# Optimization experiments

Measured on AMD Instinct MI355X. Metric: run time of the kernel, lower is better.

## Reference

```python
"""Four-layer hybrid bidirectional encoder trunk with interleaved token mixers.

Layer i uses mixer (i mod 3): A = windowed GQA (+-128) with per-head sink logit and ALiBi,
B = dense GQA with 2-D axial rotary positions over the token grid, C = LongNet-style
dilated sliding-window GQA (three (window, dilation) head groups merged by their softmax
denominators, with ALiBi). Every mixer is a Mamba-style widened branch: one combined input
projection yields q | k | v | gate columns, the attention output is multiplied by SiLU(gate)
and sent through one output projection. Pre-RMSNorm before each sub-layer, per-head QK RMSNorm
inside every attention. No separate channel mixer.

Inputs: x (BATCH, SEQ, D_MODEL) float32 plus per-layer parameters.
Output: (BATCH, SEQ, D_MODEL).
"""
import jax, jax.numpy as jnp
from jax import lax
import numpy as np

D_MODEL = 1024
BATCH = 1
SEQ = 16384
DEPTH = 4

HEAD_DIM = 64
N_MIXERS = 3
NORM_EPS = 1e-6
GRID_W = 64
A_HEADS = 16
A_KV = 4
A_G = A_HEADS // A_KV
A_WINDOW = 128
A_BLOCK = 128
B_HEADS = 16
B_KV = 4
B_G = B_HEADS // B_KV
B_BLOCK = 128
ROPE_THETA = 10000.0
C_GROUPS = ((128, 1), (512, 4), (2048, 16))
C_NGROUPS = len(C_GROUPS)
C_HEADS_PER_GROUP = 8
C_KV = 2
C_G = C_HEADS_PER_GROUP // C_KV
C_HEADS = C_NGROUPS * C_HEADS_PER_GROUP
C_BLOCK = max(w // d // 2 for w, d in C_GROUPS)

A_QW = A_HEADS * HEAD_DIM
A_KVW = A_KV * HEAD_DIM
A_OUT = A_QW
B_QW = B_HEADS * HEAD_DIM
B_KVW = B_KV * HEAD_DIM
B_OUT = B_QW
C_QW = C_HEADS * HEAD_DIM
C_KVW = C_NGROUPS * C_KV * HEAD_DIM
C_OUT = C_HEADS_PER_GROUP * HEAD_DIM
IN_WIDTH = (A_QW + 2 * A_KVW + A_OUT, B_QW + 2 * B_KVW + B_OUT, C_QW + 2 * C_KVW + C_OUT)
OUT_WIDTH = (A_OUT, B_OUT, C_OUT)


def rms_norm(x, gain):
    xf = x.astype(jnp.float32)
    y = xf * lax.rsqrt(jnp.mean(xf * xf, axis=-1, keepdims=True) + NORM_EPS)
    return (y * gain.astype(jnp.float32)).astype(x.dtype)


def alibi_slopes(n):
    return jnp.asarray(2.0 ** (-8.0 * np.arange(1, n + 1) / n), dtype=jnp.float32)


def banded_attention(q, k, v, half, block, slopes, dist_scale, sink, length):
    """Bidirectional local attention |u - u'| <= half, in banded blocks.
    q: (N, L, KV, G, Dh); k, v: (N, L, KV, Dh); L multiple of block, block >= half.
    slopes: (KV, G); ALiBi bias -slope * dist_scale * |u - u'|; sink: (KV, G) or None.
    Keys at positions >= length are masked. Returns out (N, L, KV, G, Dh) and
    log softmax denominator (N, L, KV, G) in float32."""
    n, L, kvh, g, dh = q.shape
    nb = L // block
    qb = q.reshape(n, nb, block, kvh, g, dh).astype(jnp.float32)

    def windows(t):
        tp = jnp.pad(t, ((0, 0), (block, block), (0, 0), (0, 0))).reshape(n, nb + 2, block, kvh, dh)
        return jnp.concatenate([tp[:, :-2], tp[:, 1:-1], tp[:, 2:]], axis=2).astype(jnp.float32)

    kw, vw = windows(k), windows(v)
    s = jnp.einsum("nbqkgd,nbckd->nbkgqc", qb, kw) * (dh ** -0.5)
    a = jnp.arange(block)[:, None]
    c = jnp.arange(3 * block)[None, :]
    rel = c - block - a
    kpos = jnp.arange(nb)[:, None, None] * block - block + c
    valid = (jnp.abs(rel) <= half) & (((kpos >= 0) & (kpos < length)) | (rel == 0))
    bias = -(slopes * dist_scale)[:, :, None, None] * jnp.abs(rel).astype(jnp.float32)
    s = jnp.where(valid[None, :, None, None], s + bias, -jnp.inf)
    m = jnp.max(s, axis=-1, keepdims=True)
    if sink is not None:
        sk = sink.astype(jnp.float32)[:, :, None, None]
        m = jnp.maximum(m, sk)
    p = jnp.exp(s - m)
    den = jnp.sum(p, axis=-1, keepdims=True)
    if sink is not None:
        den = den + jnp.exp(sk - m)
    o = jnp.einsum("nbkgqc,nbckd->nbqkgd", p / den, vw).reshape(n, L, kvh, g, dh)
    lse = jnp.moveaxis((m + jnp.log(den))[..., 0], 4, 2).reshape(n, L, kvh, g)
    return o.astype(q.dtype), lse


def mixer_a(h, w_in, q_gain, k_gain, sink, w_out):
    """Windowed (+-A_WINDOW) GQA with per-head sink logit, QK-norm, ALiBi, SiLU gate."""
    B, S, _ = h.shape
    q, k, v, gate = jnp.split(h @ w_in, [A_QW, A_QW + A_KVW, A_QW + 2 * A_KVW], axis=-1)
    q = rms_norm(q.reshape(B, S, A_KV, A_G, HEAD_DIM), q_gain)
    k = rms_norm(k.reshape(B, S, A_KV, HEAD_DIM), k_gain)
    v = v.reshape(B, S, A_KV, HEAD_DIM)
    slopes = alibi_slopes(A_HEADS).reshape(A_KV, A_G)
    o, _ = banded_attention(q, k, v, A_WINDOW, A_BLOCK, slopes, 1.0, sink.reshape(A_KV, A_G), S)
    return (o.reshape(B, S, A_OUT) * jax.nn.silu(gate)) @ w_out


def axial_rope_tables(S):
    rows = S // GRID_W
    row = jnp.repeat(jnp.arange(rows), GRID_W).astype(jnp.float32)
    col = jnp.tile(jnp.arange(GRID_W), rows).astype(jnp.float32)
    axis_dim = HEAD_DIM // 2
    freqs = 1.0 / (ROPE_THETA ** (jnp.arange(0, axis_dim, 2, dtype=jnp.float32) / axis_dim))
    ang = jnp.concatenate([row[:, None] * freqs, col[:, None] * freqs], axis=-1)
    return jnp.cos(ang), jnp.sin(ang)


def apply_rope(x, cos, sin):
    xf = x.astype(jnp.float32).reshape(*x.shape[:-1], HEAD_DIM // 2, 2)
    x1, x2 = xf[..., 0], xf[..., 1]
    out = jnp.stack([x1 * cos - x2 * sin, x1 * sin + x2 * cos], axis=-1)
    return out.reshape(x.shape).astype(x.dtype)


def dense_block_attention(q, k, v):
    """Bidirectional full GQA, swept in B_BLOCK-query blocks. q: (B,S,KV,G,Dh); k,v: (B,S,KV,Dh)."""
    B, S, kvh, g, dh = q.shape
    nb = S // B_BLOCK
    qb = jnp.moveaxis(q.reshape(B, nb, B_BLOCK, kvh, g, dh), 1, 0)
    kf, vf = k.astype(jnp.float32), v.astype(jnp.float32)

    def one_block(qblk):
        s = jnp.einsum("bqkgd,bskd->bkgqs", qblk.astype(jnp.float32), kf) * (dh ** -0.5)
        return jnp.einsum("bkgqs,bskd->bqkgd", jax.nn.softmax(s, axis=-1), vf)

    o = lax.map(one_block, qb)
    return jnp.moveaxis(o, 0, 1).reshape(B, S, kvh, g, dh).astype(q.dtype)


def mixer_b(h, w_in, q_gain, k_gain, w_out):
    """Dense GQA with QK RMSNorm and 2-D axial rotary positions, SiLU gate."""
    B, S, _ = h.shape
    q, k, v, gate = jnp.split(h @ w_in, [B_QW, B_QW + B_KVW, B_QW + 2 * B_KVW], axis=-1)
    q = rms_norm(q.reshape(B, S, B_KV, B_G, HEAD_DIM), q_gain)
    k = rms_norm(k.reshape(B, S, B_KV, HEAD_DIM), k_gain)
    v = v.reshape(B, S, B_KV, HEAD_DIM)
    cos, sin = axial_rope_tables(S)
    q = apply_rope(q, cos[None, :, None, None, :], sin[None, :, None, None, :])
    k = apply_rope(k, cos[None, :, None, :], sin[None, :, None, :])
    o = dense_block_attention(q, k, v)
    return (o.reshape(B, S, B_OUT) * jax.nn.silu(gate)) @ w_out


def to_strided(t, dil, L, Lp):
    B = t.shape[0]
    rest = t.shape[2:]
    t = jnp.moveaxis(t.reshape(B, L, dil, *rest), 2, 1).reshape(B * dil, L, *rest)
    return jnp.pad(t, ((0, 0), (0, Lp - L)) + ((0, 0),) * len(rest))


def from_strided(t, B, dil, L):
    rest = t.shape[2:]
    t = t[:, :L].reshape(B, dil, L, *rest)
    return jnp.moveaxis(t, 1, 2).reshape(B, L * dil, *rest)


def mixer_c(h, w_in, q_gain, k_gain, w_out):
    """LongNet-style dilated sliding-window GQA, groups merged by softmax denominators, SiLU gate."""
    B, S, _ = h.shape
    q, k, v, gate = jnp.split(h @ w_in, [C_QW, C_QW + C_KVW, C_QW + 2 * C_KVW], axis=-1)
    q = rms_norm(q.reshape(B, S, C_NGROUPS, C_KV, C_G, HEAD_DIM), q_gain)
    k = rms_norm(k.reshape(B, S, C_NGROUPS, C_KV, HEAD_DIM), k_gain)
    v = v.reshape(B, S, C_NGROUPS, C_KV, HEAD_DIM)
    slopes = alibi_slopes(C_HEADS).reshape(C_NGROUPS, C_KV, C_G)
    outs, lses = [], []
    for gi, (window, dil) in enumerate(C_GROUPS):
        half = window // dil // 2
        L = S // dil
        Lp = -(-L // C_BLOCK) * C_BLOCK
        qg = to_strided(q[:, :, gi], dil, L, Lp)
        kg = to_strided(k[:, :, gi], dil, L, Lp)
        vg = to_strided(v[:, :, gi], dil, L, Lp)
        o, lse = banded_attention(qg, kg, vg, half, C_BLOCK, slopes[gi], float(dil), None, L)
        outs.append(from_strided(o, B, dil, L))
        lses.append(from_strided(lse, B, dil, L))
    w = jax.nn.softmax(jnp.stack(lses, axis=0), axis=0)
    o = jnp.sum(w[..., None] * jnp.stack(outs, axis=0).astype(jnp.float32), axis=0).astype(h.dtype)
    return (o.reshape(B, S, C_OUT) * jax.nn.silu(gate)) @ w_out


def setup_inputs(seed: int = 0) -> dict:
    key = jax.random.key(seed)
    keys = jax.random.split(key, 1 + 6 * DEPTH)
    out = {"x": jax.random.normal(keys[0], (BATCH, SEQ, D_MODEL), jnp.float32)}
    for i in range(DEPTH):
        kind = i % N_MIXERS
        k = keys[1 + 6 * i: 7 + 6 * i]
        in_w, out_w = IN_WIDTH[kind], OUT_WIDTH[kind]
        out[f"l{i}_norm"] = 1.0 + 0.02 * jax.random.normal(k[0], (D_MODEL,), jnp.float32)
        out[f"l{i}_w_in"] = jax.random.normal(k[1], (D_MODEL, in_w), jnp.float32) * D_MODEL ** -0.5
        out[f"l{i}_q_gain"] = 1.0 + 0.02 * jax.random.normal(k[2], (HEAD_DIM,), jnp.float32)
        out[f"l{i}_k_gain"] = 1.0 + 0.02 * jax.random.normal(k[3], (HEAD_DIM,), jnp.float32)
        if kind == 0:
            out[f"l{i}_sink"] = 0.5 * jax.random.normal(k[4], (A_HEADS,), jnp.float32)
        out[f"l{i}_w_out"] = jax.random.normal(k[5], (out_w, D_MODEL), jnp.float32) * out_w ** -0.5
    return out


def reference(x, l0_norm, l0_w_in, l0_q_gain, l0_k_gain, l0_sink, l0_w_out,
              l1_norm, l1_w_in, l1_q_gain, l1_k_gain, l1_w_out,
              l2_norm, l2_w_in, l2_q_gain, l2_k_gain, l2_w_out,
              l3_norm, l3_w_in, l3_q_gain, l3_k_gain, l3_sink, l3_w_out):
    mixers = (mixer_a, mixer_b, mixer_c)
    layers = (
        (l0_norm, (l0_w_in, l0_q_gain, l0_k_gain, l0_sink, l0_w_out)),
        (l1_norm, (l1_w_in, l1_q_gain, l1_k_gain, l1_w_out)),
        (l2_norm, (l2_w_in, l2_q_gain, l2_k_gain, l2_w_out)),
        (l3_norm, (l3_w_in, l3_q_gain, l3_k_gain, l3_sink, l3_w_out)),
    )
    for i in range(DEPTH):
        norm, params = layers[i]
        x = x + mixers[i % N_MIXERS](rms_norm(x, norm), *params)
    return x
```

## Files before the change

### kernel.hip

```cpp
#include <hip/hip_runtime.h>
#include <hip/hip_cooperative_groups.h>
#include <cstdio>
#ifndef PROBE_P3
#define PROBE_P3 0
#endif
#ifndef PROBE_P1
#define PROBE_P1 0
#endif
#ifndef PROBE_B
#define PROBE_B 0
#endif
#ifndef PROBE_AC
#define PROBE_AC 0
#endif
namespace cg = cooperative_groups;

typedef unsigned short bf16_t;
typedef short bf16x8 __attribute__((ext_vector_type(8)));
typedef float f32x16 __attribute__((ext_vector_type(16)));
typedef float f32x4 __attribute__((ext_vector_type(4)));
typedef float f32x2 __attribute__((ext_vector_type(2)));
typedef unsigned u32x4 __attribute__((ext_vector_type(4)));
typedef unsigned u32x2 __attribute__((ext_vector_type(2)));
typedef __bf16 bf2_t __attribute__((ext_vector_type(2)));
#define DI __device__ __forceinline__
#define MFMA32(a, b, c) __builtin_amdgcn_mfma_f32_32x32x16_bf16((a), (b), (c), 0, 0, 0)

constexpr int S = 16384, DM = 1024;
constexpr float EPS = 1e-6f;
constexpr float LOG2E = 1.4426950408889634f;

struct Params {
  const float* x;
  const float* norm[4]; const float* w_in[4]; const float* qg[4]; const float* kg[4]; const float* sink[4]; const float* w_out[4];
  float* out;
  bf16_t* wt_in[4]; bf16_t* wt_out[4];
  bf16_t* xb; float* rs;
  bf16_t* Q; bf16_t* K; bf16_t* Vt; bf16_t* SG; bf16_t* OG;
  f32x2* rope;
  unsigned char* wt8; unsigned char* xb8; unsigned char* wo8; unsigned char* og8;
  unsigned* bar; int use_cg; int pad0;
};

DI unsigned pk_bf16(float a, float b) { f32x2 v = {a, b}; bf2_t r = __builtin_convertvector(v, bf2_t); return __builtin_bit_cast(unsigned, r); }
DI int cvt4_fp8(float a, float b, float c, float d) { int w = __builtin_amdgcn_cvt_pk_fp8_f32(a, b, 0, false); return __builtin_amdgcn_cvt_pk_fp8_f32(c, d, w, true); }
DI int cvt4_bf8(float a, float b, float c, float d) { int w; asm volatile("" : "=v"(w)); w = __builtin_amdgcn_cvt_pk_bf8_f32(a, b, w, false); return __builtin_amdgcn_cvt_pk_bf8_f32(c, d, w, true); }
typedef __attribute__((address_space(3))) unsigned lds_u32;
typedef __attribute__((address_space(1))) const unsigned glb_u32;
DI void glds16(const void* g, char* l) { __builtin_amdgcn_global_load_lds((glb_u32*)g, (lds_u32*)l, 16, 0, 0); }
DI float bf_lo(unsigned w) { return __uint_as_float(w << 16); }
DI float bf_hi(unsigned w) { return __uint_as_float(w & 0xffff0000u); }
DI int nin_of(int kind) { return kind == 2 ? 2816 : 2560; }
DI int outw_of(int kind) { return kind == 2 ? 512 : 1024; }
DI int qw_of(int kind) { return kind == 2 ? 1536 : 1024; }
DI int kvw_of(int kind) { return kind == 2 ? 384 : 256; }
DI int lds_off(int row, int c) { return row * 128 + ((c ^ ((row >> 1) & 7)) << 4); }

struct TJob { const float* src; const float* gain; bf16_t* dst; unsigned char* dst8; int N, K, k0, n0; };
DI TJob tj_decode(const Params& p, int job, const int (&cum)[9]) {
  TJob j{};
#pragma unroll
  for (int l = 0; l < 4; ++l) {
    const int kind = l % 3;
    if (job >= cum[2 * l] && job < cum[2 * l + 1]) {
      const int q = job - cum[2 * l];
      j.src = p.w_in[l]; j.gain = p.norm[l]; j.dst = p.wt_in[l]; j.dst8 = l == 1 ? p.wt8 : nullptr; j.N = nin_of(kind); j.K = 1024; j.k0 = (q & 15) * 64; j.n0 = (q >> 4) * 64;
    } else if (job >= cum[2 * l + 1] && job < cum[2 * l + 2]) {
      const int q = job - cum[2 * l + 1], K = outw_of(kind), nkt = K / 64;
      j.src = p.w_out[l]; j.gain = nullptr; j.dst = p.wt_out[l]; j.dst8 = l == 1 ? p.wo8 : nullptr; j.N = 1024; j.K = K; j.k0 = (q % nkt) * 64; j.n0 = (q / nkt) * 64;
    }
  }
  return j;
}
DI void tj_load(const TJob& j, float (&v)[16], int tid) {
#pragma unroll
  for (int r = 0; r < 16; ++r) {
    const int kk = r * 4 + (tid >> 6), nn = tid & 63;
    v[r] = j.src[(size_t)(j.k0 + kk) * j.N + j.n0 + nn];
    if (j.gain) v[r] *= j.gain[j.k0 + kk];
  }
}
DI void tj_store(const TJob& j, const float (&v)[16], float* tile, int tid) {
#pragma unroll
  for (int r = 0; r < 16; ++r) tile[(r * 4 + (tid >> 6)) * 65 + (tid & 63)] = v[r];
  __syncthreads();
#pragma unroll
  for (int i = 0; i < 2; ++i) {
    const int nn = (tid >> 3) + 32 * i, kc = (tid & 7) * 8;
    u32x4 w;
    w.x = pk_bf16(tile[(kc + 0) * 65 + nn], tile[(kc + 1) * 65 + nn]);
    w.y = pk_bf16(tile[(kc + 2) * 65 + nn], tile[(kc + 3) * 65 + nn]);
    w.z = pk_bf16(tile[(kc + 4) * 65 + nn], tile[(kc + 5) * 65 + nn]);
    w.w = pk_bf16(tile[(kc + 6) * 65 + nn], tile[(kc + 7) * 65 + nn]);
    if (j.dst8) {
      u32x2 w8;
      w8.x = (unsigned)cvt4_fp8(32.f * tile[(kc + 0) * 65 + nn], 32.f * tile[(kc + 1) * 65 + nn], 32.f * tile[(kc + 2) * 65 + nn], 32.f * tile[(kc + 3) * 65 + nn]);
      w8.y = (unsigned)cvt4_fp8(32.f * tile[(kc + 4) * 65 + nn], 32.f * tile[(kc + 5) * 65 + nn], 32.f * tile[(kc + 6) * 65 + nn], 32.f * tile[(kc + 7) * 65 + nn]);
      *(u32x2*)(j.dst8 + (size_t)(j.n0 + nn) * 1024 + j.k0 + kc) = w8;
    } else {
      *(u32x4*)(j.dst + (size_t)(j.n0 + nn) * j.K + j.k0 + kc) = w;
    }
  }
  __syncthreads();
}

DI void phase0(const Params& p, char* lds) {
  int tid_ = threadIdx.x; asm volatile("" : "+v"(tid_));
  const int tid = tid_, G = gridDim.x, lane = tid & 63, wid = tid >> 6;
  float* tile = (float*)lds;
  int cum[9]; cum[0] = 0;
#pragma unroll
  for (int l = 0; l < 4; ++l) { const int kind = l % 3; cum[2 * l + 1] = cum[2 * l] + 16 * (nin_of(kind) / 64); cum[2 * l + 2] = cum[2 * l + 1] + (outw_of(kind) / 64) * 16; }
  const int total = cum[8];
  if ((int)blockIdx.x < total) {
    float va[16], vb[16];
    TJob ja = tj_decode(p, blockIdx.x, cum), jb{};
    tj_load(ja, va, tid);
    for (int job = blockIdx.x; job < total; job += 2 * G) {
      const bool hb = job + G < total, hc = job + 2 * G < total;
      if (hb) { jb = tj_decode(p, job + G, cum); tj_load(jb, vb, tid); }
      tj_store(ja, va, tile, tid);
      if (hc) { ja = tj_decode(p, job + 2 * G, cum); tj_load(ja, va, tid); }
      if (hb) tj_store(jb, vb, tile, tid);
    }
  }
  for (int r0 = blockIdx.x * 4 + wid; r0 < S; r0 += G * 16) {
    f32x4 v[4][4];
#pragma unroll
    for (int q = 0; q < 4; ++q) {
      const int r = r0 + q * G * 4;
      if (r < S) {
#pragma unroll
        for (int i = 0; i < 4; ++i) v[q][i] = *(const f32x4*)(p.x + (size_t)r * DM + i * 256 + lane * 4);
      }
    }
#pragma unroll
    for (int q = 0; q < 4; ++q) {
      const int r = r0 + q * G * 4;
      if (r < S) {
        float ss = 0.f;
#pragma unroll
        for (int i = 0; i < 4; ++i) {
          const f32x4 x4 = v[q][i];
          ss += x4.x * x4.x + x4.y * x4.y + x4.z * x4.z + x4.w * x4.w;
          u32x2 w; w.x = pk_bf16(x4.x, x4.y); w.y = pk_bf16(x4.z, x4.w);
          *(u32x2*)(p.xb + (size_t)r * DM + i * 256 + lane * 4) = w;
        }
#pragma unroll
        for (int o = 32; o >= 1; o >>= 1) ss += __shfl_xor(ss, o);
        if (lane == 0) p.rs[r] = ss;
        else if (lane < 4) p.rs[lane * S + r] = 0.f;
      }
// ... 196 lines not shown
        if (kind == 1) {
#pragma unroll
          for (int i = 0; i < 2; ++i)
#pragma unroll
            for (int r = 0; r < 16; ++r) {
              const int d = 32 * i + 8 * (r >> 2) + 4 * h + (r & 3);
              *(unsigned char*)(wl + d * 68 + j * 32 + l32) = (unsigned char)(__builtin_amdgcn_cvt_pk_fp8_f32(v[i][r], v[i][r], 0, false) & 0xff);
            }
        } else
#pragma unroll
        for (int i = 0; i < 2; ++i)
#pragma unroll
          for (int r = 0; r < 16; r += 2) {
            const unsigned w = pk_bf16(v[i][r], v[i][r + 1]);
            const int d = 32 * i + 8 * (r >> 2) + 4 * h + (r & 3);
            *(bf16_t*)(wl + d * 132 + (j * 32 + l32) * 2) = (bf16_t)(w & 0xffff);
            *(bf16_t*)(wl + (d + 1) * 132 + (j * 32 + l32) * 2) = (bf16_t)(w >> 16);
          }
      } else {
#pragma unroll
        for (int i = 0; i < 2; ++i)
#pragma unroll
          for (int g = 0; g < 4; ++g) {
            float s4[4];
#pragma unroll
            for (int e = 0; e < 4; ++e) { const float u = v[i][4 * g + e]; s4[e] = u * __builtin_amdgcn_rcpf(1.0f + __builtin_amdgcn_exp2f(-u * LOG2E)); }
            u32x2 w; w.x = pk_bf16(s4[0], s4[1]); w.y = pk_bf16(s4[2], s4[3]);
            *(u32x2*)(wl + (j * 32 + l32) * 144 + (32 * i + 8 * g + 4 * h) * 2) = w;
          }
      }
    }
    const int tb = t0 + wn * 64;
    if (kind == 1 && hb < nqh + 2 * nkh) {
      if (hb < nqh + nkh) {
      } else {
        unsigned char* vbase = (unsigned char*)p.Vt + ((size_t)(hb - nqh - nkh) * 256 + (tb >> 6)) * 4096;
#pragma unroll
        for (int ps = 0; ps < 4; ++ps) {
          const int id = ps * 64 + lane, d = id >> 2, cq = id & 3, hh = cq >> 1, mq = cq & 1;
          const char* src = wl + d * 68 + 32 * mq + 4 * hh;
          u32x4 val; val.x = *(const unsigned*)(src); val.y = *(const unsigned*)(src + 8); val.z = *(const unsigned*)(src + 16); val.w = *(const unsigned*)(src + 24);
          *(u32x4*)(vbase + d * 64 + 16 * cq) = val;
        }
      }
    } else if (hb >= nqh + nkh && hb < nqh + 2 * nkh) {
      const int slot = hb - nqh - nkh;
      const int dsh = kind == 2 ? 2 * (slot >> 1) : 0, dil = 1 << dsh;
      bf16_t* vbase = p.Vt + (size_t)slot * 64 * S;
#pragma unroll 4
      for (int ps = 0; ps < 16; ++ps) {
        const int u = ps * 64 + lane, d = u >> 4, m = u & 15, c = m & (dil - 1), kq = m >> dsh;
        const char* src = wl + d * 132 + (c + dil * 4 * kq) * 2;
        const unsigned a0 = *(const bf16_t*)(src), a1 = *(const bf16_t*)(src + dil * 2), a2 = *(const bf16_t*)(src + dil * 4), a3 = *(const bf16_t*)(src + dil * 6);
        u32x2 w; w.x = a0 | (a1 << 16); w.y = a2 | (a3 << 16);
        const int pi = (c << (14 - dsh)) + (tb >> dsh) + 4 * kq;
        const int lo = pi & 15, pos = (pi & ~15) | (lo & 3) | (((lo >> 2) & 1) << 3) | (((lo >> 3) & 1) << 2);
        *(u32x2*)(vbase + (size_t)(pos >> 6) * 4096 + d * 64 + (pos & 63)) = w;
      }
    } else {
      bf16_t* dbase; size_t pitch;
      if (hb < nqh) { dbase = p.Q + (size_t)tb * QW + hb * 64; pitch = QW; }
      else if (hb < nqh + nkh) { dbase = p.K + ((size_t)(hb - nqh) * S + tb) * 64; pitch = 64; }
      else { dbase = p.SG + (size_t)tb * OW + (hb - nqh - 2 * nkh) * 64; pitch = OW; }
#pragma unroll
      for (int ps = 0; ps < 8; ++ps) {
        const int row = ps * 8 + (lane >> 3), ch = lane & 7;
        const u32x4 val = *(const u32x4*)(wl + row * 144 + ch * 16);
        *(u32x4*)(dbase + (size_t)row * pitch + ch * 8) = val;
      }
    }
  }
}

DI void phase_outproj(const Params& p, int l, char* lds, bool dry = false) {
  const int kind = l % 3, OW = outw_of(kind);
  int tid_ = threadIdx.x; asm volatile("" : "+v"(tid_));
  const int tid = tid_, lane = tid & 63, wid = tid >> 6, wm = wid >> 1, wn = wid & 1, l32 = lane & 31, h = lane >> 5;
  const float* xres = l == 0 ? p.x : p.out;
  float* rsn = p.rs + (l + 1) * S;
  const int ntiles = 8 * (S / 128);
  for (int idx = blockIdx.x; idx < ntiles; idx += gridDim.x) {
    const int ti = idx >> 3, fi = idx & 7; int f0 = fi * 128, t0 = ti * 128;
    f32x16 acc[2][2];
    if (l == 1) gemm_tile<true>((const bf16_t*)p.wo8, (const bf16_t*)p.og8, 512, f0, t0, lds, acc);
    else gemm_tile<false>(p.wt_out[l], p.OG, OW, f0, t0, lds, acc);
    asm volatile("" : "+s"(t0), "+s"(f0));
    char* wl = lds + wid * 8704;
#pragma unroll
    for (int j = 0; j < 2; ++j) {
#pragma unroll
      for (int i = 0; i < 2; ++i)
#pragma unroll
        for (int g = 0; g < 4; ++g) {
          f32x4 a; a.x = acc[i][j][4 * g]; a.y = acc[i][j][4 * g + 1]; a.z = acc[i][j][4 * g + 2]; a.w = acc[i][j][4 * g + 3];
          *(f32x4*)(wl + l32 * 272 + (32 * i + 8 * g + 4 * h) * 4) = a;
        }
#pragma unroll
      for (int ps = 0; ps < 8; ++ps) {
        const int row = ps * 4 + (lane >> 4), ch = lane & 15;
        f32x4 a = *(const f32x4*)(wl + row * 272 + ch * 16);
        if (l == 1) { a.x *= (1.0f / 2048.0f); a.y *= (1.0f / 2048.0f); a.z *= (1.0f / 2048.0f); a.w *= (1.0f / 2048.0f); }
        const int t = t0 + wn * 64 + j * 32 + row;
        const size_t o = (size_t)t * DM + f0 + wm * 64 + ch * 4;
        f32x4 xv = *(const f32x4*)(xres + o);
        xv.x += a.x; xv.y += a.y; xv.z += a.z; xv.w += a.w;
        *(f32x4*)(p.out + o) = xv;
        if (l < 3) {
          if (l == 0) { *(int*)(p.xb8 + o) = cvt4_fp8(xv.x, xv.y, xv.z, xv.w); }
          else { u32x2 w; w.x = pk_bf16(xv.x, xv.y); w.y = pk_bf16(xv.z, xv.w); *(u32x2*)(p.xb + o) = w; }
          float ss = xv.x * xv.x + xv.y * xv.y + xv.z * xv.z + xv.w * xv.w;
          ss += __shfl_xor(ss, 1); ss += __shfl_xor(ss, 2); ss += __shfl_xor(ss, 4); ss += __shfl_xor(ss, 8);
          if (ch == 0 && !dry) atomicAdd(rsn + t, ss);
        }
      }
    }
  }
}

template <bool MASKED>
DI void attn_group(const bf16_t* __restrict__ Qp, int qld, const bf16_t* __restrict__ Kp, int kld, const bf16_t* __restrict__ Vtp,
                   int T0, int qs, int dsh, int W, float slope_c, float sc, float Mc, f32x16 (&oacc)[2], float& lsum, char* lds) {
  int tid_ = threadIdx.x; asm volatile("" : "+v"(tid_));
  const int tid = tid_, lane = tid & 63, wid = tid >> 6, l32 = lane & 31, h = lane >> 5;
  const int dil = 1 << dsh, L = S >> dsh, c_d = T0 & (dil - 1), U0 = T0 >> dsh;
  const int tq = T0 + qs * (wid * 32 + l32);
  const int tq_lo = T0 + qs * (wid * 32), tq_hi = tq_lo + qs * 31;
  bf16x8 qf[4];
#pragma unroll
  for (int kk = 0; kk < 4; ++kk) qf[kk] = *(const bf16x8*)(Qp + (size_t)tq * qld + 16 * kk + 8 * h);
  int Ub = 0, Ue = S;
  if (MASKED) {
    const int Wd = W >> dsh, lo = U0 - Wd, hi = U0 + (qs >> dsh) * 127 + Wd + 1;
    Ub = lo < 0 ? 0 : (lo & ~63);
    Ue = hi < L ? hi : L;
  }
  const int ntiles = (Ue - Ub + 63) >> 6;
  const int r0 = tid >> 3, c = tid & 7;
  const bf16_t* kg = Kp + (size_t)(c_d + dil * (Ub + r0)) * kld + c * 8;
  const size_t kstep32 = (size_t)(dil * 32) * kld, kstep64 = (size_t)(dil * 64) * kld;
  const bf16_t* vg = Vtp + (size_t)((c_d * L + Ub) >> 6) * 4096 + r0 * 64 + c * 8;
  u32x4 R0[4], R1[4];
  auto gload = [&](u32x4 (&R)[4], int t) {
#pragma unroll
    for (int i = 0; i < 2; ++i) { R[i] = *(const u32x4*)(kg + t * kstep64 + i * kstep32); R[2 + i] = *(const u32x4*)(vg + 2048 * i + (size_t)t * 4096); }
  };
  auto lstore = [&](const u32x4 (&R)[4], int buf) {
    char* d = lds + buf * 16384;
#pragma unroll
    for (int i = 0; i < 2; ++i) { const int off = lds_off(r0 + 32 * i, c); *(u32x4*)(d + off) = R[i]; *(u32x4*)(d + 8192 + off) = R[2 + i]; }
  };
  auto step = [&](int t, u32x4 (&Ra)[4], const u32x4 (&Rb)[4]) {
    if (t + 2 < ntiles) gload(Ra, t + 2);
    __builtin_amdgcn_sched_barrier(0);
    const int tile_tok0 = c_d + dil * (Ub + 64 * t);
    bool active = true;
    if (MASKED) active = !(tile_tok0 > tq_hi + W || tile_tok0 + dil * 63 < tq_lo - W);
    if (active) {
      const char* kb = lds + (t & 1) * 16384;
      const char* vb = kb + 8192;
      f32x16 sacc[2];
#pragma unroll
      for (int kt = 0; kt < 2; ++kt)
#pragma unroll
        for (int r = 0; r < 16; ++r) sacc[kt][r] = -Mc;
      bf16x8 kf[2][4];
#pragma unroll
      for (int kk = 0; kk < 4; ++kk)
#pragma unroll
        for (int kt = 0; kt < 2; ++kt) kf[kt][kk] = *(const bf16x8*)(kb + lds_off(32 * kt + l32, 2 * kk + h));
      __builtin_amdgcn_sched_barrier(0);
#pragma unroll
      for (int kk = 0; kk < 4; ++kk)
#pragma unroll
        for (int kt = 0; kt < 2; ++kt) sacc[kt] = MFMA32(kf[kt][kk], qf[kk], sacc[kt]);
      bf16x8 vf[4][2];
#pragma unroll
      for (int s = 0; s < 4; ++s)
#pragma unroll
        for (int i = 0; i < 2; ++i) vf[s][i] = *(const bf16x8*)(vb + lds_off(32 * i + l32, 2 * s + h));
      __builtin_amdgcn_sched_barrier(0);
      if (MASKED) {
        const float Wf = (float)W, ndil = -(float)dil;
        const float nd1 = __uint_as_float(__builtin_amdgcn_readfirstlane(__float_as_uint(ndil)));
        const float nd2 = __uint_as_float(__builtin_amdgcn_readfirstlane(__float_as_uint(2.f * ndil)));
// ... 123 lines not shown
    for (int s = 0; s < 2; ++s)
#pragma unroll
      for (int i = 0; i < 2; ++i) vf[s][i] = *(const bf16x8*)(lds + 8192 + lds_off(32 * i + l32, 2 * s + h));
  }
  int bcur = 0;
  auto tile = [&](int t, u32x4 (&Rload)[4], const u32x4 (&Rstore)[4]) {
    if (t + 3 < n) gload(Rload, t + 3);
    FENCE();
    const int bnext = bcur == 2 ? 0 : bcur + 1, bwr = bnext == 2 ? 0 : bnext + 1;
    const char* cur = lds + bcur * 16384;
    const char* nxt = lds + bnext * 16384;
    half(SA, SB, nxt, cur + 8192, 0);
    half(SB, SA, nxt + 4096, cur + 8192, 1);
    if (t + 2 < n) lstore(Rstore, bwr);
    bcur = bnext;
    __syncthreads();
  };
#pragma unroll 1
  for (int t = 0; t < n; t += 2) { tile(t, R1, R0); tile(t + 1, R0, R1); }
#pragma unroll
  for (int s = 0; s < 2; ++s)
#pragma unroll
    for (int i = 0; i < 2; ++i) oacc[i] = MFMA32(vf[s][i], pf[s], oacc[i]);
  lsum += ls0 + ls1;
}


template <bool SHIFTED>
DI void attn_dense_fp8(const unsigned char* __restrict__ Qp, const unsigned char* __restrict__ Kp, const unsigned char* __restrict__ Vp, int T0, float shift,
                       f32x16 (&oacc)[2], float& lsum, char* lds) {
  int tid_ = threadIdx.x; asm volatile("" : "+v"(tid_));
  const int tid = tid_, lane = tid & 63, wid = tid >> 6, l32 = lane & 31, h = lane >> 5;
  const int tq = T0 + wid * 32 + l32;
  const v8i qf = widen4(*(const u32x4*)(Qp + (size_t)tq * 32 + h * 16));
  const int lr = tid >> 2, lc = (tid & 3) ^ ((lr >> 2) & 3);
  const unsigned goff = (unsigned)(lr * 64 + lc * 16);
#define kg (Kp + goff)
#define vg (Vp + goff)
  constexpr int n = S / 64;
  const int kP = (wid & 1) * 64 + lane, krow = kP >> 1, kc = (kP & 1) ^ ((krow >> 3) & 1);
  const unsigned koff4 = (unsigned)(krow * 32 + kc * 16);
  int fo4[2];
#pragma unroll
  for (int x = 0; x < 2; ++x) fo4[x] = (32 * x + l32) * 32 + ((h ^ ((l32 >> 3) & 1)) << 4);
  int fo[2][2];
#pragma unroll
  for (int x = 0; x < 2; ++x) { fo[x][0] = off8(32 * x + l32, 2 * h); fo[x][1] = off8(32 * x + l32, 2 * h + 1); }
  f32x16 zs;
#pragma unroll
  for (int r = 0; r < 16; ++r) zs[r] = 0.f;
  f32x16 SA[2], SB[2];
  v8i kf[2], vf[2], pf;
  float ls0 = 0.f, ls1 = 0.f;
#define FENCE() __builtin_amdgcn_sched_barrier(0)
#define EXA(i) pa[i] = __builtin_amdgcn_exp2f(SHIFTED ? Sc[0][i] - shift : Sc[0][i])
#define EXB(i) pb[i] = __builtin_amdgcn_exp2f(SHIFTED ? Sc[1][i] - shift : Sc[1][i])
  auto tile = [&](const f32x16 (&Sc)[2], f32x16 (&Sn)[2], const char* k2, const char* v0) {
    float pa[16], pb[16];
    FENCE();
    Sn[0] = MFMA4(kf[0], qf, zs);
    EXA(0); EXA(1); EXA(2); EXA(3); EXA(4); EXA(5); EXA(6); EXA(7); EXA(8); EXA(9); EXA(10);                     FENCE();
    oacc[0] = MFMA8(vf[0], pf, oacc[0], 1);     kf[0] = widen4(*(const u32x4*)(k2 + fo4[0]));
    EXA(11); EXA(12); EXA(13); EXA(14); EXA(15); EXB(0); EXB(1); EXB(2); EXB(3); EXB(4); EXB(5);
    v8i pn;
#pragma unroll
    for (int w = 0; w < 4; ++w) pn[w] = cvt4_bf8(pa[4 * w], pa[4 * w + 1], pa[4 * w + 2], pa[4 * w + 3]);
#pragma unroll
    for (int r = 0; r < 16; r += 2) { ls0 += pa[r]; ls1 += pa[r + 1]; }
    asm volatile("" : "+v"(ls0), "+v"(ls1));                                                                    FENCE();
    Sn[1] = MFMA4(kf[1], qf, zs);               vf[0] = ld32(v0 + fo[0][0], v0 + fo[0][1]);
    EXB(6); EXB(7); EXB(8); EXB(9); EXB(10); EXB(11); EXB(12); EXB(13); EXB(14); EXB(15);                         FENCE();
    oacc[1] = MFMA8(vf[1], pf, oacc[1], 1);     kf[1] = widen4(*(const u32x4*)(k2 + fo4[1]));
    FENCE();
    vf[1] = ld32(v0 + fo[1][0], v0 + fo[1][1]);
#pragma unroll
    for (int w = 0; w < 4; ++w) pn[4 + w] = cvt4_bf8(pb[4 * w], pb[4 * w + 1], pb[4 * w + 2], pb[4 * w + 3]);
#pragma unroll
    for (int r = 0; r < 16; r += 2) { ls0 += pb[r]; ls1 += pb[r + 1]; }
    asm volatile("" : "+v"(ls0), "+v"(ls1));
    FENCE();
    pf = pn;
  };
  auto tbase = [&](int k) { return ((k >> 1) & 3) * 16384 + (k & 1) * 8192; };
  auto dmat = [&](int k) {
    char* d = lds + tbase(k);
    glds16(Vp + (size_t)k * 4096 + goff, d + 4096 + tid * 16);
    glds16(Kp + (size_t)k * 2048 + koff4, d + kP * 16);
  };
  dmat(0); dmat(1); dmat(2); dmat(3); dmat(4); dmat(5);
  asm volatile("s_waitcnt vmcnt(0)" ::: "memory");
  __builtin_amdgcn_s_barrier();
  {
    kf[0] = widen4(*(const u32x4*)(lds + fo4[0])); kf[1] = widen4(*(const u32x4*)(lds + fo4[1]));
    SA[0] = MFMA4(kf[0], qf, zs); SA[1] = MFMA4(kf[1], qf, zs);
    kf[0] = widen4(*(const u32x4*)(lds + 8192 + fo4[0])); kf[1] = widen4(*(const u32x4*)(lds + 8192 + fo4[1]));
    vf[0] = ld32(lds + 4096 + fo[0][0], lds + 4096 + fo[0][1]); vf[1] = ld32(lds + 4096 + fo[1][0], lds + 4096 + fo[1][1]);
#pragma unroll
    for (int w = 0; w < 8; ++w) pf[w] = 0;
  }
#pragma unroll 1
  for (int t8 = 0; t8 < n; t8 += 8) {
#pragma unroll
    for (int u = 0; u < 4; ++u) {
      const int t = t8 + 2 * u;
      const bool more = t + 6 < n;
      if (more) {
        char* d = lds + ((u + 3) & 3) * 16384;
        glds16(Vp + (size_t)(t + 6) * 4096 + goff, d + 4096 + tid * 16);
        glds16(Vp + (size_t)(t + 7) * 4096 + goff, d + 8192 + 4096 + tid * 16);
        glds16(Kp + (size_t)(t + 6) * 2048 + koff4, d + kP * 16); glds16(Kp + (size_t)(t + 7) * 2048 + koff4, d + 8192 + kP * 16);
      }
      tile(SA, SB, lds + ((u + 1) & 3) * 16384, lds + u * 16384 + 4096);
      tile(SB, SA, lds + ((u + 1) & 3) * 16384 + 8192, lds + u * 16384 + 8192 + 4096);
      if (more) asm volatile("s_waitcnt vmcnt(4) lgkmcnt(0)" ::: "memory");
      else asm volatile("s_waitcnt vmcnt(0) lgkmcnt(0)" ::: "memory");
      __builtin_amdgcn_s_barrier();
    }
  }
  oacc[0] = MFMA8(vf[0], pf, oacc[0], 1);
  oacc[1] = MFMA8(vf[1], pf, oacc[1], 1);
  lsum += ls0 + ls1;
#undef EXA
#undef EXB
#undef kg
#undef vg
}

DI float gain_bound(const float* qg, const float* kg) {
  float a = 0.f, b = 0.f;
  for (int i = 0; i < 64; ++i) { a = fmaxf(a, fabsf(qg[i])); b = fmaxf(b, fabsf(kg[i])); }
  return 8.0f * a * b;
}

template <bool F8>
DI void attn_store(const Params& p, const f32x16 (&oacc)[2], float ltot, int t, int OW, int ocol) {
  const int h = (threadIdx.x & 63) >> 5;
  const float inv = (F8 ? 64.0f : 1.0f) / ltot;
#pragma unroll
  for (int i = 0; i < 2; ++i)
#pragma unroll
    for (int g = 0; g < 4; ++g) {
      const size_t o = (size_t)t * OW + ocol + 32 * i + 8 * g + 4 * h;
      const u32x2 sg = *(const u32x2*)(p.SG + o);
      u32x2 w;
      w.x = pk_bf16(oacc[i][4 * g] * inv * bf_lo(sg.x), oacc[i][4 * g + 1] * inv * bf_hi(sg.x));
      w.y = pk_bf16(oacc[i][4 * g + 2] * inv * bf_lo(sg.y), oacc[i][4 * g + 3] * inv * bf_hi(sg.y));
      if (F8) *(int*)(p.og8 + o) = cvt4_fp8(oacc[i][4 * g] * inv * bf_lo(sg.x), oacc[i][4 * g + 1] * inv * bf_hi(sg.x), oacc[i][4 * g + 2] * inv * bf_lo(sg.y), oacc[i][4 * g + 3] * inv * bf_hi(sg.y));
      else *(u32x2*)(p.OG + o) = w;
    }
}

DI void phase_attn(const Params& p, int l, char* lds) {
  const int kind = l % 3;
  const int tid = threadIdx.x, lane = tid & 63, wid = tid >> 6, l32 = lane & 31;
  const float bound = gain_bound(p.qg[l], p.kg[l]);
  const float sc = 0.125f * LOG2E;
  if (kind == 0) {
    for (int idx = blockIdx.x; idx < 16 * 128; idx += gridDim.x) {
      const int head = idx & 15, qt = idx >> 4, T0 = qt * 128;
      const float sk = p.sink[l][head], M = fmaxf(bound, sk);
      const float slope = exp2f(-0.5f * (float)(head + 1));
      f32x16 oacc[2]; float lsum = 0.f;
#pragma unroll
      for (int i = 0; i < 2; ++i)
#pragma unroll
        for (int r = 0; r < 16; ++r) oacc[i][r] = 0.f;
      attn_group<true>(p.Q + head * 64, 1024, p.K + (size_t)(head >> 2) * S * 64, 64, p.Vt + (size_t)(head >> 2) * 64 * S, T0, 1, 0, 128, slope * LOG2E, sc, M * LOG2E, oacc, lsum, lds);
      float ltot = lsum + __shfl_xor(lsum, 32);
      ltot += __builtin_amdgcn_exp2f((sk - M) * LOG2E);
      attn_store<false>(p, oacc, ltot, T0 + wid * 32 + l32, 1024, head * 64);
    }
  } else if (kind == 1) {
    for (int idx = blockIdx.x; idx < 16 * 128; idx += gridDim.x) {
      const int kvh = (idx & 7) >> 1, rest = ((idx >> 3) << 1) | (idx & 1), head = kvh * 4 + (rest & 3), qt = rest >> 2, T0 = qt * 128;
      f32x16 oacc[2]; float lsum = 0.f;
#pragma unroll
      for (int i = 0; i < 2; ++i)
#pragma unroll
        for (int r = 0; r < 16; ++r) oacc[i][r] = 0.f;
      const float Mc = bound * LOG2E;
      if (Mc > 14.f) attn_dense_fp8<true>((const unsigned char*)p.Q + (size_t)head * S * 32, (const unsigned char*)p.K + (size_t)kvh * S * 32, (const unsigned char*)p.Vt + (size_t)kvh * 64 * S, T0, Mc - 14.f, oacc, lsum, lds);
      else attn_dense_fp8<false>((const unsigned char*)p.Q + (size_t)head * S * 32, (const unsigned char*)p.K + (size_t)kvh * S * 32, (const unsigned char*)p.Vt + (size_t)kvh * 64 * S, T0, 0.f, oacc, lsum, lds);
      const float ltot = lsum + __shfl_xor(lsum, 32);
      attn_store<true>(p, oacc, ltot, T0 + wid * 32 + l32, 1024, head * 64);
    }
  } else {
    for (int idx = blockIdx.x; idx < 8 * 128; idx += gridDim.x) {
      const int slot = idx & 7, set = idx >> 3, T0 = (set >> 4) * 2048 + (set & 15);
      f32x16 oacc[2]; float lsum = 0.f;
#pragma unroll
      for (int i = 0; i < 2; ++i)
#pragma unroll
        for (int r = 0; r < 16; ++r) oacc[i][r] = 0.f;
      for (int gi = 0; gi < 3; ++gi) {
        const int head = gi * 8 + slot, kvs = gi * 2 + (slot >> 2), dsh = 2 * gi, W = 64 << dsh;
        const float slope = exp2f(-8.0f * (float)(head + 1) / 24.0f);
        attn_group<true>(p.Q + head * 64, 1536, p.K + (size_t)kvs * S * 64, 64, p.Vt + (size_t)kvs * 64 * S, T0, 16, dsh, W, slope * LOG2E, sc, bound * LOG2E, oacc, lsum, lds);
      }
      const float ltot = lsum + __shfl_xor(lsum, 32);
      attn_store<false>(p, oacc, ltot, T0 + 16 * (wid * 32 + l32), 512, slot * 64);
    }
  }
}


#define XB_TMO      128
#define XB_XCNT(j)  (256  + 64 * (j))
#define XB_XSUB(j)  (1280 + 64 * (j))
#define XB_XGEN(j)  (2304 + 64 * (j))
#define XB_TOP      3328
#define XB_TOPGEN   3392
#define XCD_BAR_WORDS 3456
#define XB_SPIN_CAP (1u << 18)
DI unsigned xb_ld(unsigned* p) { return __hip_atomic_load(p, __ATOMIC_RELAXED, __HIP_MEMORY_SCOPE_AGENT); }
DI unsigned xb_add(unsigned* p, unsigned v) { return __hip_atomic_fetch_add(p, v, __ATOMIC_RELAXED, __HIP_MEMORY_SCOPE_AGENT); }
DI unsigned xb_xcc_id() { return (unsigned)__builtin_amdgcn_s_getreg((3 << 11) | 20) & 0xFu; }
#define XB_SPIN(cond, bar) do { unsigned _sp = 0; while (cond) { __builtin_amdgcn_s_sleep(1); \
    if ((++_sp & 255u) == 0u) { if (xb_ld(&(bar)[XB_TMO])) break; if (_sp > XB_SPIN_CAP) { atomicAdd(&(bar)[XB_TMO], 1u); break; } } } } while (0)
struct XcdBarrier { unsigned* bar; unsigned x; unsigned nloc, nx; };
DI XcdBarrier xcd_barrier_post(unsigned* bar) {
  XcdBarrier b; b.bar = bar; b.x = xb_xcc_id(); b.nloc = 0u; b.nx = 0u;
  if (threadIdx.x == 0) (void)xb_add(&bar[XB_XCNT(b.x)], 1u);
  return b;
}
DI void xcd_barrier_complete(unsigned* bar, unsigned x, unsigned& nloc, unsigned& nx) {
  const unsigned G = gridDim.x;
  unsigned sum, cnt, mine, sp = 0u;
  for (;;) {
    sum = 0u; cnt = 0u; mine = 0u;
#pragma unroll
    for (unsigned j = 0; j < 16; ++j) { const unsigned c = xb_ld(&bar[XB_XCNT(j)]); sum += c; cnt += (c > 0u) ? 1u : 0u; mine = (j == x) ? c : mine; }
    if (sum == G) break;
    __builtin_amdgcn_s_sleep(1);
    if ((++sp & 255u) == 0u) { if (xb_ld(&bar[XB_TMO])) break; if (sp > XB_SPIN_CAP) { atomicAdd(&bar[XB_TMO], 1u); break; } }
  }
  nloc = mine > 0u ? mine : 1u; nx = cnt > 0u ? cnt : 1u;
}
DI void xcd_barrier(XcdBarrier& b) {
  asm volatile("s_waitcnt vmcnt(0)" ::: "memory");
  if (b.nloc == 0u) {
    unsigned nl, nxx;
    xcd_barrier_complete(b.bar, b.x, nl, nxx);
    b.nloc = __builtin_amdgcn_readfirstlane(nl); b.nx = __builtin_amdgcn_readfirstlane(nxx);
  }
  __syncthreads();
  if (threadIdx.x == 0) {
    unsigned* bar = b.bar;
    __builtin_amdgcn_s_waitcnt(0);
    const unsigned nloc = b.nloc, nx = b.nx;
    const unsigned old = xb_add(&bar[XB_XSUB(b.x)], 1u);
    const unsigned gen = old / nloc;
    if (old + 1u == (gen + 1u) * nloc) {
      __builtin_amdgcn_fence(__ATOMIC_RELEASE, "agent");
      asm volatile("s_waitcnt vmcnt(0)" ::: "memory");
      const unsigned og = xb_add(&bar[XB_TOP], 1u);
      const unsigned tg = og / nx;
      if (og + 1u == (tg + 1u) * nx) xb_add(&bar[XB_TOPGEN], 1u);
      else XB_SPIN(xb_ld(&bar[XB_TOPGEN]) == tg, bar);
      __builtin_amdgcn_fence(__ATOMIC_ACQUIRE, "agent");
      xb_add(&bar[XB_XGEN(b.x)], 1u);
      asm volatile("s_waitcnt vmcnt(0)" ::: "memory");
    } else {
      XB_SPIN(xb_ld(&bar[XB_XGEN(b.x)]) == gen, bar);
      __builtin_amdgcn_fence(__ATOMIC_ACQUIRE, "agent");
      asm volatile("s_waitcnt vmcnt(0)" ::: "memory");
    }
  }
  __syncthreads();
}

__global__ void __launch_bounds__(256, 2) mega(Params p) {
  __shared__ __attribute__((aligned(16))) char lds[65536];
  cg::grid_group grid = cg::this_grid();
  XcdBarrier xb = xcd_barrier_post(p.bar);
#define GRID_SYNC() do { if (p.use_cg) grid.sync(); else xcd_barrier(xb); } while (0)
  phase0(p, lds);
  GRID_SYNC();
  for (int l = 0; l < 4; ++l) {
    phase_inproj(p, l, lds);
#if PROBE_P1
    phase_inproj(p, l, lds);
#endif
    GRID_SYNC();
    phase_attn(p, l, lds);
#if PROBE_B
    if (l == 1) phase_attn(p, l, lds);
#endif
#if PROBE_AC
    if (l != 1) phase_attn(p, l, lds);
#endif
    GRID_SYNC();
    phase_outproj(p, l, lds);
#if PROBE_P3
    if (l == 0) phase_outproj(p, l, lds, true);
#endif
    if (l < 3) GRID_SYNC();
  }
}

extern "C" void kernel_launch(void* const* d_in, const int* in_sizes, int n_in, void* d_out, int out_size, void* d_ws, size_t ws_size, hipStream_t stream) {
  static int grid_blocks = 0;
  if (!grid_blocks) {
    int dev = 0, cus = 0, per_cu = 0;
    (void)hipGetDevice(&dev);
    (void)hipDeviceGetAttribute(&cus, hipDeviceAttributeMultiprocessorCount, dev);
    (void)hipOccupancyMaxActiveBlocksPerMultiprocessor(&per_cu, mega, 256, 0);
    if (per_cu > 2) per_cu = 2;
    grid_blocks = cus * per_cu;
  }
  Params p{};
  p.x = (const float*)d_in[0];
  const int base[4] = {1, 7, 12, 17};
  for (int l = 0; l < 4; ++l) {
    const int b = base[l], hs = (l % 3 == 0) ? 1 : 0;
    p.norm[l] = (const float*)d_in[b]; p.w_in[l] = (const float*)d_in[b + 1]; p.qg[l] = (const float*)d_in[b + 2]; p.kg[l] = (const float*)d_in[b + 3];
    p.sink[l] = hs ? (const float*)d_in[b + 4] : (const float*)d_in[b + 3];
    p.w_out[l] = (const float*)d_in[b + 4 + hs];
  }
  p.out = (float*)d_out;
  char* w = (char*)d_ws; size_t off = 0;
  auto take = [&](size_t bytes) { char* r = w + off; off += (bytes + 255) & ~(size_t)255; return r; };
  p.bar = (unsigned*)take((size_t)XCD_BAR_WORDS * 4); p.use_cg = 0; p.pad0 = 0;
  for (int l = 0; l < 4; ++l) {
    const int kind = l % 3, nin = kind == 2 ? 2816 : 2560, ow = kind == 2 ? 512 : 1024;
    p.wt_in[l] = (bf16_t*)take((size_t)nin * 1024 * 2);
    p.wt_out[l] = (bf16_t*)take((size_t)1024 * ow * 2);
  }
  p.xb = (bf16_t*)take((size_t)S * 1024 * 2);
  p.rs = (float*)take((size_t)4 * S * 4);
  p.Q = (bf16_t*)take((size_t)S * 1536 * 2);
  p.K = (bf16_t*)take((size_t)S * 384 * 2);
  p.Vt = (bf16_t*)take((size_t)6 * 64 * S * 2);
  p.SG = (bf16_t*)take((size_t)S * 1024 * 2);
  p.OG = (bf16_t*)take((size_t)S * 1024 * 2);
  p.rope = (f32x2*)take((size_t)320 * 16 * 8);
  p.wt8 = (unsigned char*)take((size_t)2560 * 1024);
  p.xb8 = (unsigned char*)take((size_t)S * 1024);
  p.wo8 = (unsigned char*)take((size_t)1024 * 1024);
  p.og8 = (unsigned char*)take((size_t)S * 1024);
  (void)hipMemsetAsync(p.bar, 0, (size_t)XCD_BAR_WORDS * 4, stream);
  void* args[] = {&p};
  hipError_t e = hipLaunchCooperativeKernel((void*)mega, dim3(grid_blocks), dim3(256), args, 0, stream);
  if (e != hipSuccess) fprintf(stderr, "coop launch failed: %s (grid %d)\n", hipGetErrorString(e), grid_blocks);
}
```

Measured before the change: 1.836 ms.

## Drop FP8 out-projection path for layer 1 and split K-tile DMA across waves

Removes the FP8 output-projection path for the dense-attention layer (og8/wo8 buffers, the scale factor and the fp8 GEMM), so layer 1's out-projection goes back to the bf16 GEMM. In the dense FP8 attention loader, each K tile is now fetched by only half the waves (selected via readfirstlane) instead of every wave issuing both K loads, which cuts redundant global-to-LDS DMA, and the vmcnt wait drops from 4 to 3 to match. This trades some GEMM throughput on layer 1 for better accuracy and simpler code, while reducing load-issue pressure in attention.

```diff
diff --git a/kernel.hip b/kernel.hip
--- a/kernel.hip
+++ b/kernel.hip
@@ -38,7 +38,7 @@
   bf16_t* xb; float* rs;
   bf16_t* Q; bf16_t* K; bf16_t* Vt; bf16_t* SG; bf16_t* OG;
   f32x2* rope;
-  unsigned char* wt8; unsigned char* xb8; unsigned char* wo8; unsigned char* og8;
+  unsigned char* wt8; unsigned char* xb8;
   unsigned* bar; int use_cg; int pad0;
 };
 
@@ -67,7 +67,7 @@
       j.src = p.w_in[l]; j.gain = p.norm[l]; j.dst = p.wt_in[l]; j.dst8 = l == 1 ? p.wt8 : nullptr; j.N = nin_of(kind); j.K = 1024; j.k0 = (q & 15) * 64; j.n0 = (q >> 4) * 64;
     } else if (job >= cum[2 * l + 1] && job < cum[2 * l + 2]) {
       const int q = job - cum[2 * l + 1], K = outw_of(kind), nkt = K / 64;
-      j.src = p.w_out[l]; j.gain = nullptr; j.dst = p.wt_out[l]; j.dst8 = l == 1 ? p.wo8 : nullptr; j.N = 1024; j.K = K; j.k0 = (q % nkt) * 64; j.n0 = (q / nkt) * 64;
+      j.src = p.w_out[l]; j.gain = nullptr; j.dst = p.wt_out[l]; j.N = 1024; j.K = K; j.k0 = (q % nkt) * 64; j.n0 = (q / nkt) * 64;
     }
   }
   return j;
@@ -430,8 +430,7 @@
   for (int idx = blockIdx.x; idx < ntiles; idx += gridDim.x) {
     const int ti = idx >> 3, fi = idx & 7; int f0 = fi * 128, t0 = ti * 128;
     f32x16 acc[2][2];
-    if (l == 1) gemm_tile<true>((const bf16_t*)p.wo8, (const bf16_t*)p.og8, 512, f0, t0, lds, acc);
-    else gemm_tile<false>(p.wt_out[l], p.OG, OW, f0, t0, lds, acc);
+    gemm_tile<false>(p.wt_out[l], p.OG, OW, f0, t0, lds, acc);
     asm volatile("" : "+s"(t0), "+s"(f0));
     char* wl = lds + wid * 8704;
 #pragma unroll
@@ -446,8 +445,7 @@
 #pragma unroll
       for (int ps = 0; ps < 8; ++ps) {
         const int row = ps * 4 + (lane >> 4), ch = lane & 15;
-        f32x4 a = *(const f32x4*)(wl + row * 272 + ch * 16);
-        if (l == 1) { a.x *= (1.0f / 2048.0f); a.y *= (1.0f / 2048.0f); a.z *= (1.0f / 2048.0f); a.w *= (1.0f / 2048.0f); }
+        const f32x4 a = *(const f32x4*)(wl + row * 272 + ch * 16);
         const int t = t0 + wn * 64 + j * 32 + row;
         const size_t o = (size_t)t * DM + f0 + wm * 64 + ch * 4;
         f32x4 xv = *(const f32x4*)(xres + o);
@@ -737,12 +735,11 @@
     pf = pn;
   };
   auto tbase = [&](int k) { return ((k >> 1) & 3) * 16384 + (k & 1) * 8192; };
-  auto dmat = [&](int k) {
-    char* d = lds + tbase(k);
-    glds16(Vp + (size_t)k * 4096 + goff, d + 4096 + tid * 16);
-    glds16(Kp + (size_t)k * 2048 + koff4, d + kP * 16);
-  };
-  dmat(0); dmat(1); dmat(2); dmat(3); dmat(4); dmat(5);
+  const int wsel = __builtin_amdgcn_readfirstlane(wid >> 1);
+  auto dmav = [&](int k) { glds16(Vp + (size_t)k * 4096 + goff, lds + tbase(k) + 4096 + tid * 16); };
+  auto dmak = [&](int kpair) { const int k = kpair + wsel; glds16(Kp + (size_t)k * 2048 + koff4, lds + tbase(k) + kP * 16); };
+  dmav(0); dmav(1); dmav(2); dmav(3); dmav(4); dmav(5);
+  dmak(0); dmak(2); dmak(4);
   asm volatile("s_waitcnt vmcnt(0)" ::: "memory");
   __builtin_amdgcn_s_barrier();
   {
@@ -763,11 +760,11 @@
         char* d = lds + ((u + 3) & 3) * 16384;
         glds16(Vp + (size_t)(t + 6) * 4096 + goff, d + 4096 + tid * 16);
         glds16(Vp + (size_t)(t + 7) * 4096 + goff, d + 8192 + 4096 + tid * 16);
-        glds16(Kp + (size_t)(t + 6) * 2048 + koff4, d + kP * 16); glds16(Kp + (size_t)(t + 7) * 2048 + koff4, d + 8192 + kP * 16);
+        glds16(Kp + (size_t)(t + 6 + wsel) * 2048 + koff4, d + wsel * 8192 + kP * 16);
       }
       tile(SA, SB, lds + ((u + 1) & 3) * 16384, lds + u * 16384 + 4096);
       tile(SB, SA, lds + ((u + 1) & 3) * 16384 + 8192, lds + u * 16384 + 8192 + 4096);
-      if (more) asm volatile("s_waitcnt vmcnt(4) lgkmcnt(0)" ::: "memory");
+      if (more) asm volatile("s_waitcnt vmcnt(3) lgkmcnt(0)" ::: "memory");
       else asm volatile("s_waitcnt vmcnt(0) lgkmcnt(0)" ::: "memory");
       __builtin_amdgcn_s_barrier();
     }
@@ -787,10 +784,9 @@
   return 8.0f * a * b;
 }
 
-template <bool F8>
 DI void attn_store(const Params& p, const f32x16 (&oacc)[2], float ltot, int t, int OW, int ocol) {
   const int h = (threadIdx.x & 63) >> 5;
-  const float inv = (F8 ? 64.0f : 1.0f) / ltot;
+  const float inv = 1.0f / ltot;
 #pragma unroll
   for (int i = 0; i < 2; ++i)
 #pragma unroll
@@ -800,8 +796,7 @@
       u32x2 w;
       w.x = pk_bf16(oacc[i][4 * g] * inv * bf_lo(sg.x), oacc[i][4 * g + 1] * inv * bf_hi(sg.x));
       w.y = pk_bf16(oacc[i][4 * g + 2] * inv * bf_lo(sg.y), oacc[i][4 * g + 3] * inv * bf_hi(sg.y));
-      if (F8) *(int*)(p.og8 + o) = cvt4_fp8(oacc[i][4 * g] * inv * bf_lo(sg.x), oacc[i][4 * g + 1] * inv * bf_hi(sg.x), oacc[i][4 * g + 2] * inv * bf_lo(sg.y), oacc[i][4 * g + 3] * inv * bf_hi(sg.y));
-      else *(u32x2*)(p.OG + o) = w;
+      *(u32x2*)(p.OG + o) = w;
     }
 }
 
@@ -823,7 +818,7 @@
       attn_group<true>(p.Q + head * 64, 1024, p.K + (size_t)(head >> 2) * S * 64, 64, p.Vt + (size_t)(head >> 2) * 64 * S, T0, 1, 0, 128, slope * LOG2E, sc, M * LOG2E, oacc, lsum, lds);
       float ltot = lsum + __shfl_xor(lsum, 32);
       ltot += __builtin_amdgcn_exp2f((sk - M) * LOG2E);
-      attn_store<false>(p, oacc, ltot, T0 + wid * 32 + l32, 1024, head * 64);
+      attn_store(p, oacc, ltot, T0 + wid * 32 + l32, 1024, head * 64);
     }
   } else if (kind == 1) {
     for (int idx = blockIdx.x; idx < 16 * 128; idx += gridDim.x) {
@@ -837,7 +832,7 @@
       if (Mc > 14.f) attn_dense_fp8<true>((const unsigned char*)p.Q + (size_t)head * S * 32, (const unsigned char*)p.K + (size_t)kvh * S * 32, (const unsigned char*)p.Vt + (size_t)kvh * 64 * S, T0, Mc - 14.f, oacc, lsum, lds);
       else attn_dense_fp8<false>((const unsigned char*)p.Q + (size_t)head * S * 32, (const unsigned char*)p.K + (size_t)kvh * S * 32, (const unsigned char*)p.Vt + (size_t)kvh * 64 * S, T0, 0.f, oacc, lsum, lds);
       const float ltot = lsum + __shfl_xor(lsum, 32);
-      attn_store<true>(p, oacc, ltot, T0 + wid * 32 + l32, 1024, head * 64);
+      attn_store(p, oacc, ltot, T0 + wid * 32 + l32, 1024, head * 64);
     }
   } else {
     for (int idx = blockIdx.x; idx < 8 * 128; idx += gridDim.x) {
@@ -853,7 +848,7 @@
         attn_group<true>(p.Q + head * 64, 1536, p.K + (size_t)kvs * S * 64, 64, p.Vt + (size_t)kvs * 64 * S, T0, 16, dsh, W, slope * LOG2E, sc, bound * LOG2E, oacc, lsum, lds);
       }
       const float ltot = lsum + __shfl_xor(lsum, 32);
-      attn_store<false>(p, oacc, ltot, T0 + 16 * (wid * 32 + l32), 512, slot * 64);
+      attn_store(p, oacc, ltot, T0 + 16 * (wid * 32 + l32), 512, slot * 64);
     }
   }
 }
@@ -991,8 +986,6 @@
   p.rope = (f32x2*)take((size_t)320 * 16 * 8);
   p.wt8 = (unsigned char*)take((size_t)2560 * 1024);
   p.xb8 = (unsigned char*)take((size_t)S * 1024);
-  p.wo8 = (unsigned char*)take((size_t)1024 * 1024);
-  p.og8 = (unsigned char*)take((size_t)S * 1024);
   (void)hipMemsetAsync(p.bar, 0, (size_t)XCD_BAR_WORDS * 4, stream);
   void* args[] = {&p};
   hipError_t e = hipLaunchCooperativeKernel((void*)mega, dim3(grid_blocks), dim3(256), args, 0, stream);
```

Result: no change. 1.820 ms (-0.9%).
